# Kernel optimization log

Measured on AMD Instinct MI355X. Metric: run time of the kernel, lower is better.

## Reference

```python
import jax, jax.numpy as jnp
from jax import lax
import numpy as np

D_MODEL = 1024
BATCH = 16
SEQ = 4096
DEPTH = 2
DEC_BATCH = 32
DEC_SEQ = 64
PAST_LEN = 4096

CHUNK = 64
N_MIXERS = 2
N_POOL_LAYERS = (DEPTH + 1) // 2
N_GDN_LAYERS = DEPTH // 2
EPS = 1e-6

POOL_EXPAND = 2
POOL_WIDTH = POOL_EXPAND * D_MODEL
POOL_WINDOWS = (2, 4, 8, 16)
N_POOL_GROUPS = len(POOL_WINDOWS)
POOL_GROUP_DIM = POOL_WIDTH // N_POOL_GROUPS
POOL_BUF = max(POOL_WINDOWS) - 1

GDN_HEAD_DIM = 128
GDN_QK_HEADS = D_MODEL // GDN_HEAD_DIM
GDN_V_HEADS = 2 * GDN_QK_HEADS
GDN_KEY_DIM = GDN_QK_HEADS * GDN_HEAD_DIM
GDN_VALUE_DIM = GDN_V_HEADS * GDN_HEAD_DIM
GDN_CONV_DIM = 2 * GDN_KEY_DIM + GDN_VALUE_DIM
GDN_CONV_WIDTH = 4
GDN_IN_DIM = GDN_CONV_DIM + GDN_VALUE_DIM + 2 * GDN_V_HEADS


def _rmsnorm(x, gain):
    xf = x.astype(jnp.float32)
    r = lax.rsqrt(jnp.mean(xf * xf, axis=-1, keepdims=True) + EPS)
    return xf * r * gain.astype(jnp.float32)


def _l2norm(x):
    xf = x.astype(jnp.float32)
    return xf * lax.rsqrt(jnp.sum(xf * xf, axis=-1, keepdims=True) + EPS)


def _pool_mixer(h, buf, start, w_in, w_group, scale, w_out):
    bsz, seqlen, _ = h.shape
    proj = h @ w_in
    u, z = proj[..., :POOL_WIDTH], proj[..., POOL_WIDTH:]
    ext = jnp.concatenate([buf.astype(u.dtype), u], axis=1)
    cs = jnp.cumsum(ext.astype(jnp.float32), axis=1)
    cs = jnp.pad(cs, ((0, 0), (1, 0), (0, 0)))
    pos = (start + jnp.arange(seqlen)).astype(jnp.float32)
    p = POOL_BUF
    pooled = []
    for gi, w in enumerate(POOL_WINDOWS):
        lo, hi = gi * POOL_GROUP_DIM, (gi + 1) * POOL_GROUP_DIM
        wsum = cs[:, p + 1:p + 1 + seqlen, lo:hi] - cs[:, p + 1 - w:p + 1 - w + seqlen, lo:hi]
        cnt = jnp.minimum(pos + 1.0, float(w))
        pooled.append(wsum / cnt[None, :, None])
    pooled = jnp.concatenate(pooled, axis=-1)
    d = (pooled - u.astype(jnp.float32)).reshape(bsz, seqlen, N_POOL_GROUPS, POOL_GROUP_DIM)
    y = jnp.einsum('blgc,gcd->blgd', d, w_group.astype(jnp.float32)).reshape(bsz, seqlen, POOL_WIDTH)
    y = y * scale.astype(jnp.float32) * jax.nn.silu(z.astype(jnp.float32))
    out = y.astype(h.dtype) @ w_out
    return out, ext[:, -POOL_BUF:]


def _chunked_gated_delta(q, k, v, g, beta, s0):
    bsz, seqlen, nh, dk = q.shape
    dv = v.shape[-1]
    c = min(CHUNK, seqlen)
    n = seqlen // c
    f32 = jnp.float32

    def blk(t):
        return t.astype(f32).reshape(bsz, n, c, nh, t.shape[-1]).transpose(0, 3, 1, 2, 4)

    qb, kb_, vb = blk(q), blk(k), blk(v)
    gb = g.astype(f32).reshape(bsz, n, c, nh).transpose(0, 3, 1, 2)
    bb = beta.astype(f32).reshape(bsz, n, c, nh).transpose(0, 3, 1, 2)
    gc = jnp.cumsum(gb, axis=-1)
    idx = jnp.arange(c)
    incl = idx[:, None] >= idx[None, :]
    strict = idx[:, None] > idx[None, :]
    diff = gc[..., :, None] - gc[..., None, :]
    decay = jnp.where(incl, jnp.exp(jnp.where(incl, diff, 0.0)), 0.0)
    kbeta = kb_ * bb[..., None]
    lmat = jnp.where(strict, jnp.einsum('bhncd,bhnjd->bhncj', kbeta, kb_) * decay, 0.0)
    rhs = jnp.concatenate([vb * bb[..., None], kbeta * jnp.exp(gc)[..., None]], axis=-1)
    sol = lax.linalg.triangular_solve(lmat, rhs, left_side=True, lower=True, unit_diagonal=True)
    value, kcd = sol[..., :dv], sol[..., dv:]
    aqk = jnp.einsum('bhncd,bhnjd->bhncj', qb, kb_) * decay
    qdec = qb * jnp.exp(gc)[..., None]
    glast = gc[..., -1]
    kdec = kb_ * jnp.exp(glast[..., None] - gc)[..., None]
    xs = tuple(jnp.moveaxis(t, 2, 0) for t in (value, kcd, aqk, qdec, kdec, glast))

    def step(s, inp):
        val, kc, a, qd, kd, gl = inp
        v_new = val - jnp.einsum('bhcd,bhde->bhce', kc, s)
        o = jnp.einsum('bhcd,bhde->bhce', qd, s) + jnp.einsum('bhcj,bhje->bhce', a, v_new)
        s = s * jnp.exp(gl)[..., None, None] + jnp.einsum('bhcd,bhce->bhde', kd, v_new)
        return s, o

    s_fin, o = lax.scan(step, s0.astype(f32), xs)
    o = o.transpose(1, 0, 3, 2, 4).reshape(bsz, seqlen, nh, dv)
    return o, s_fin


def _gdn_mixer(h, conv_buf, s0, w_in, conv_w, a_log, dt_bias, norm_w, w_out):
    bsz, seqlen, _ = h.shape
    proj = h @ w_in
    o1 = GDN_CONV_DIM
    o2 = o1 + GDN_VALUE_DIM
    o3 = o2 + GDN_V_HEADS
    qkv, z, a, b = proj[..., :o1], proj[..., o1:o2], proj[..., o2:o3], proj[..., o3:]
    ext = jnp.concatenate([conv_buf.astype(qkv.dtype), qkv], axis=1)
    conv = ext[:, 0:seqlen] * conv_w[0]
    for t in range(1, GDN_CONV_WIDTH):
        conv = conv + ext[:, t:t + seqlen] * conv_w[t]
    conv = jax.nn.silu(conv)
    q = conv[..., :GDN_KEY_DIM].reshape(bsz, seqlen, GDN_QK_HEADS, GDN_HEAD_DIM)
    k = conv[..., GDN_KEY_DIM:2 * GDN_KEY_DIM].reshape(bsz, seqlen, GDN_QK_HEADS, GDN_HEAD_DIM)
    v = conv[..., 2 * GDN_KEY_DIM:].reshape(bsz, seqlen, GDN_V_HEADS, GDN_HEAD_DIM)
    rep = GDN_V_HEADS // GDN_QK_HEADS
    q = jnp.repeat(_l2norm(q) * GDN_HEAD_DIM ** -0.5, rep, axis=2)
    k = jnp.repeat(_l2norm(k), rep, axis=2)
    beta = jax.nn.sigmoid(b.astype(jnp.float32))
    g = -jnp.exp(a_log.astype(jnp.float32)) * jax.nn.softplus(a.astype(jnp.float32) + dt_bias.astype(jnp.float32))
    o, s_new = _chunked_gated_delta(q, k, v, g, beta, s0)
    zg = jax.nn.silu(z.astype(jnp.float32)).reshape(bsz, seqlen, GDN_V_HEADS, GDN_HEAD_DIM)
    o = _rmsnorm(o, norm_w) * zg
    out = o.reshape(bsz, seqlen, GDN_VALUE_DIM).astype(h.dtype) @ w_out
    return out, ext[:, -(GDN_CONV_WIDTH - 1):], s_new


def _trunk(x, c, pool_bufs, conv_bufs, rec_states, start,
           norm_gain, ada_w, ada_b, pool_w_in, pool_w_group, pool_scale, pool_w_out,
           gdn_w_in, gdn_conv_w, gdn_a_log, gdn_dt_bias, gdn_norm_w, gdn_w_out, final_gain):
    new_pool, new_conv, new_rec = [], [], []
    for i in range(DEPTH):
        mod = jax.nn.silu(c) @ ada_w[i] + ada_b[i]
        shift, scale, gate = jnp.split(mod, 3, axis=-1)
        h = (_rmsnorm(x, norm_gain[i]) * (1.0 + scale[:, None, :]) + shift[:, None, :]).astype(x.dtype)
        j = i // N_MIXERS
        if i % N_MIXERS == 0:
            out, buf = _pool_mixer(h, pool_bufs[j], start, pool_w_in[j], pool_w_group[j],
                                   pool_scale[j], pool_w_out[j])
            new_pool.append(buf)
        else:
            out, cbuf, s_new = _gdn_mixer(h, conv_bufs[j], rec_states[j], gdn_w_in[j], gdn_conv_w[j],
                                          gdn_a_log[j], gdn_dt_bias[j], gdn_norm_w[j], gdn_w_out[j])
            new_conv.append(cbuf)
            new_rec.append(s_new)
        x = x + gate[:, None, :] * out
    y = _rmsnorm(x, final_gain).astype(x.dtype)
    return y, jnp.stack(new_pool), jnp.stack(new_conv), jnp.stack(new_rec)


def setup_inputs(seed: int = 0) -> dict:
    key = jax.random.key(seed)
    ks = jax.random.split(key, 24)
    f32 = jnp.float32

    def nrm(k, shape, s):
        return jax.random.normal(k, shape, f32) * s

    dt = jnp.exp(jax.random.uniform(ks[17], (N_GDN_LAYERS, GDN_V_HEADS), f32, np.log(0.001), np.log(0.1)))
    return {
        'x_prompt': nrm(ks[0], (BATCH, SEQ, D_MODEL), 1.0),
        'x_sample': nrm(ks[1], (DEC_BATCH, DEC_SEQ, D_MODEL), 1.0),
        'c_prompt': nrm(ks[2], (BATCH, D_MODEL), 1.0),
        'c_sample': nrm(ks[3], (DEC_BATCH, D_MODEL), 1.0),
        'state_pool': nrm(ks[4], (N_POOL_LAYERS, DEC_BATCH, POOL_BUF, POOL_WIDTH), 1.0),
        'state_conv': nrm(ks[5], (N_GDN_LAYERS, DEC_BATCH, GDN_CONV_WIDTH - 1, GDN_CONV_DIM), 1.0),
        'state_rec': nrm(ks[6], (N_GDN_LAYERS, DEC_BATCH, GDN_V_HEADS, GDN_HEAD_DIM, GDN_HEAD_DIM), GDN_HEAD_DIM ** -0.5),
        'norm_gain': 1.0 + nrm(ks[7], (DEPTH, D_MODEL), 0.05),
        'ada_w': nrm(ks[8], (DEPTH, D_MODEL, 3 * D_MODEL), 0.5 * D_MODEL ** -0.5),
        'ada_b': nrm(ks[9], (DEPTH, 3 * D_MODEL), 0.02),
        'pool_w_in': nrm(ks[10], (N_POOL_LAYERS, D_MODEL, 2 * POOL_WIDTH), D_MODEL ** -0.5),
        'pool_w_group': nrm(ks[11], (N_POOL_LAYERS, N_POOL_GROUPS, POOL_GROUP_DIM, POOL_GROUP_DIM), POOL_GROUP_DIM ** -0.5),
        'pool_scale': 1.0 + nrm(ks[12], (N_POOL_LAYERS, POOL_WIDTH), 0.1),
        'pool_w_out': nrm(ks[13], (N_POOL_LAYERS, POOL_WIDTH, D_MODEL), POOL_WIDTH ** -0.5),
        'gdn_w_in': nrm(ks[14], (N_GDN_LAYERS, D_MODEL, GDN_IN_DIM), D_MODEL ** -0.5),
        'gdn_conv_w': nrm(ks[15], (N_GDN_LAYERS, GDN_CONV_WIDTH, GDN_CONV_DIM), 0.5),
        'gdn_a_log': jnp.log(jax.random.uniform(ks[16], (N_GDN_LAYERS, GDN_V_HEADS), f32, 1.0, 16.0)),
        'gdn_dt_bias': jnp.log(jnp.expm1(dt)),
        'gdn_norm_w': 1.0 + nrm(ks[18], (N_GDN_LAYERS, GDN_HEAD_DIM), 0.05),
        'gdn_w_out': nrm(ks[19], (N_GDN_LAYERS, GDN_VALUE_DIM, D_MODEL), GDN_VALUE_DIM ** -0.5),
        'final_gain': 1.0 + nrm(ks[20], (D_MODEL,), 0.05),
    }


def reference(x_prompt, x_sample, c_prompt, c_sample, state_pool, state_conv, state_rec,
              norm_gain, ada_w, ada_b, pool_w_in, pool_w_group, pool_scale, pool_w_out,
              gdn_w_in, gdn_conv_w, gdn_a_log, gdn_dt_bias, gdn_norm_w, gdn_w_out, final_gain):
    nb = x_prompt.shape[0]
    zero_pool = jnp.zeros((N_POOL_LAYERS, nb, POOL_BUF, POOL_WIDTH), x_prompt.dtype)
    zero_conv = jnp.zeros((N_GDN_LAYERS, nb, GDN_CONV_WIDTH - 1, GDN_CONV_DIM), x_prompt.dtype)
    zero_rec = jnp.zeros((N_GDN_LAYERS, nb, GDN_V_HEADS, GDN_HEAD_DIM, GDN_HEAD_DIM), jnp.float32)
    y_prompt, pool_p, conv_p, rec_p = _trunk(
        x_prompt, c_prompt, zero_pool, zero_conv, zero_rec, 0,
        norm_gain, ada_w, ada_b, pool_w_in, pool_w_group, pool_scale, pool_w_out,
        gdn_w_in, gdn_conv_w, gdn_a_log, gdn_dt_bias, gdn_norm_w, gdn_w_out, final_gain)
    y_sample, pool_s, conv_s, rec_s = _trunk(
        x_sample, c_sample, state_pool, state_conv, state_rec, PAST_LEN,
        norm_gain, ada_w, ada_b, pool_w_in, pool_w_group, pool_scale, pool_w_out,
        gdn_w_in, gdn_conv_w, gdn_a_log, gdn_dt_bias, gdn_norm_w, gdn_w_out, final_gain)
    return (y_prompt, y_sample, pool_p, conv_p, rec_p, pool_s, conv_s, rec_s)
```

## Files before the change

kernel.hip:

```cpp
#include <hip/hip_runtime.h>
#include <hip/hip_cooperative_groups.h>
#include <cstdio>
namespace cg = cooperative_groups;

#define LAS __attribute__((address_space(3)))
typedef unsigned short bf16_t;
typedef short bf16x8 __attribute__((ext_vector_type(8)));
typedef short bf16x4 __attribute__((ext_vector_type(4)));
typedef float f32x4 __attribute__((ext_vector_type(4)));
typedef unsigned u32x4 __attribute__((ext_vector_type(4)));
typedef unsigned u32x2 __attribute__((ext_vector_type(2)));

constexpr int DM = 1024, TP = 65536, TS = 2048, T = TP + TS, NSEQ = 48, NCHUNK = T / 64;
constexpr int NT = 512, LDS_BYTES = 147456;
constexpr float EPS = 1e-6f;

constexpr size_t SZ_BIG = (size_t)T * 2048 * 2;
constexpr size_t WS_W1T = 0;
constexpr size_t WS_WGT = WS_W1T + (size_t)4096 * 1024 * 2;
constexpr size_t WS_W2T = WS_WGT + (size_t)2048 * 512 * 2;
constexpr size_t WS_W3T = WS_W2T + (size_t)1024 * 2048 * 2;
constexpr size_t WS_W4T = WS_W3T + (size_t)6400 * 1024 * 2;
constexpr size_t WS_MOD = WS_W4T + (size_t)1024 * 2048 * 2;
constexpr size_t WS_AB = WS_MOD + (size_t)2 * 48 * 3072 * 4;
// ... 115 lines not shown
            PG8_WAIT_L(8); PG8_BAR; PG8_WAIT_L(0); PG8_MMA(0, 0, At, B0); PG8_BAR; PG8_SCHED;
            PG8_LDB(B1, 0, 1); PG8_STAGE(PG8_SB(0, 0), b2, voffB);
            PG8_BAR; PG8_WAIT_L(0); PG8_MMA(0, 1, At, B1); PG8_BAR;
            PG8_LDA(At, 0, 1); PG8_STAGE(PG8_SA(0, 0), a2, voffA);
            PG8_BAR; PG8_WAIT_L(0); PG8_MMA(1, 0, At, B0); PG8_BAR; PG8_SCHED;
            PG8_STAGE(PG8_SB(0, 1), b2 + hsB, voffB);
            PG8_WAIT_V(6); PG8_BAR; PG8_MMA(1, 1, At, B1); PG8_BAR;
            PG8_LDB(B0, 1, 0); PG8_SCHED; PG8_LDA(At, 1, 0); PG8_STAGE(PG8_SA(0, 1), a2 + hsA, voffA);
            PG8_WAIT_L(8); PG8_BAR; PG8_WAIT_L(0); PG8_MMA(0, 0, At, B0); PG8_BAR; PG8_SCHED;
            PG8_LDB(B1, 1, 1); PG8_STAGE(PG8_SB(1, 0), b3, voffB);
            PG8_BAR; PG8_WAIT_L(0); PG8_MMA(0, 1, At, B1); PG8_BAR;
            PG8_LDA(At, 1, 1); PG8_STAGE(PG8_SA(1, 0), a3, voffA);
            PG8_BAR; PG8_WAIT_L(0); PG8_MMA(1, 0, At, B0); PG8_BAR; PG8_SCHED;
            PG8_STAGE(PG8_SB(1, 1), b3 + hsB, voffB);
            PG8_WAIT_V(6); PG8_BAR; PG8_MMA(1, 1, At, B1); PG8_BAR;
        }
        E(acc, cur, wr, wc, fr, fq);
        if (!has_next) break;
#pragma unroll
        for (int a = 0; a < 2; ++a)
#pragma unroll
            for (int b = 0; b < 2; ++b)
#pragma unroll
                for (int m = 0; m < 4; ++m)
#pragma unroll
                    for (int n = 0; n < 2; ++n) acc[a][b][m][n] = (f32x4){0.f, 0.f, 0.f, 0.f};
        cur = nxt; cA = nA; cB = nB; ++ui;
    }
    PG8_WAIT_V(0);
    if (wr == 0) PG8_BAR;
    PG8_BAR;
#undef PG8_SA
#undef PG8_SB
#undef PG8_STAGE
#undef PG8_LDA
#undef PG8_LDB
#undef PG8_MMA
#undef PG8_WAIT_V
#undef PG8_WAIT_L
#undef PG8_BAR
#undef PG8_SCHED
#undef PG8_APTR
#undef PG8_BPTR
}

struct EpiL0In {
    static constexpr bool PERM = true;
    bf16_t* U; bf16_t* SZ;
    __device__ __forceinline__ void operator()(const f32x4 (&acc)[2][2][4][2], const Unit& u, int wr, int wc, int fr, int fq) const {
        const int row0 = u.pm * BM + wr * 64 + fr; const bool isz = u.pn >= 8;
        bf16_t* base = isz ? SZ : U; const int col0 = (isz ? u.pn - 8 : u.pn) * BM + wc * 32 + 8 * fq;
#pragma unroll
        for (int ai = 0; ai < 2; ++ai)
#pragma unroll
            for (int m = 0; m < 4; ++m) { bf16_t* rowp = base + (size_t)(row0 + ai * HALF + m * 16) * 2048 + col0;
#pragma unroll
                for (int bj = 0; bj < 2; ++bj) { f32x4 v0 = acc[ai][bj][m][0], v1 = acc[ai][bj][m][1];
                    if (isz) {
#pragma unroll
                        for (int j = 0; j < 4; ++j) { v0[j] = silu_f(v0[j]); v1[j] = silu_f(v1[j]); } }
                    u32x4 w; w.x = cvt_pk_bf16(v0[0], v0[1]); w.y = cvt_pk_bf16(v0[2], v0[3]); w.z = cvt_pk_bf16(v1[0], v1[1]); w.w = cvt_pk_bf16(v1[2], v1[3]);
                    *(u32x4*)(rowp + bj * HALF) = w; } }
    }
};
struct EpiGrp {
    static constexpr bool PERM = true;
    bf16_t* YY; const bf16_t* SZ; const float* scale;
    __device__ __forceinline__ void operator()(const f32x4 (&acc)[2][2][4][2], const Unit& u, int wr, int wc, int fr, int fq) const {
        const int row0 = u.pm * BM + wr * 64 + fr; const int col0 = u.pn * BM + wc * 32 + 8 * fq;
        f32x4 sc[2][2];
#pragma unroll
        for (int bj = 0; bj < 2; ++bj) { sc[bj][0] = *(const f32x4*)(scale + col0 + bj * HALF); sc[bj][1] = *(const f32x4*)(scale + col0 + bj * HALF + 4); }
#pragma unroll
        for (int ai = 0; ai < 2; ++ai)
#pragma unroll
            for (int m = 0; m < 4; ++m) { const size_t off = (size_t)(row0 + ai * HALF + m * 16) * 2048 + col0;
#pragma unroll
                for (int bj = 0; bj < 2; ++bj) { const u32x4 z = *(const u32x4*)(SZ + off + bj * HALF); float zf[8]; unpack8(z, zf);
                    const f32x4 v0 = acc[ai][bj][m][0] * sc[bj][0], v1 = acc[ai][bj][m][1] * sc[bj][1];
                    u32x4 w; w.x = cvt_pk_bf16(v0[0] * zf[0], v0[1] * zf[1]); w.y = cvt_pk_bf16(v0[2] * zf[2], v0[3] * zf[3]); w.z = cvt_pk_bf16(v1[0] * zf[4], v1[1] * zf[5]); w.w = cvt_pk_bf16(v1[2] * zf[6], v1[3] * zf[7]);
                    *(u32x4*)(YY + off + bj * HALF) = w; } }
    }
};
struct EpiRes {
    static constexpr bool PERM = false;
    const float* base_lo; const float* base_hi; float* OUT; const float* gate;
    __device__ __forceinline__ void operator()(const f32x4 (&acc)[2][2][4][2], const Unit& u, int wr, int wc, int fr, int fq) const {
        const int row0 = u.pm * BM + wr * 64 + fr, col0 = u.pn * BM + wc * 32 + 4 * fq;
#pragma unroll
        for (int ai = 0; ai < 2; ++ai)
#pragma unroll
            for (int m = 0; m < 4; ++m) { const int row = row0 + ai * HALF + m * 16; const float* gp = gate + (size_t)seq_of_row(row) * 3072 + col0;
                const float* bp = (row < TP ? base_lo + (size_t)row * 1024 : base_hi + (size_t)(row - TP) * 1024) + col0; float* op = OUT + (size_t)row * 1024 + col0;
#pragma unroll
                for (int bj = 0; bj < 2; ++bj)
#pragma unroll
                    for (int n = 0; n < 2; ++n) { const f32x4 gv = *(const f32x4*)(gp + bj * HALF + n * 16); const f32x4 bs = *(const f32x4*)(bp + bj * HALF + n * 16);
                        *(f32x4*)(op + bj * HALF + n * 16) = bs + gv * acc[ai][bj][m][n]; } }
    }
};
struct EpiL1In {
    static constexpr bool PERM = true;
    bf16_t* QKV; bf16_t* STASH; float* AB;
    __device__ __forceinline__ void operator()(const f32x4 (&acc)[2][2][4][2], const Unit& u, int wr, int wc, int fr, int fq) const {
        const int row0 = u.pm * BM + wr * 64 + fr;
        if (u.pn < 16) {
            const int col0 = u.pn * BM + wc * 32 + 8 * fq;
#pragma unroll
            for (int ai = 0; ai < 2; ++ai)
#pragma unroll
                for (int m = 0; m < 4; ++m) { const int row = row0 + ai * HALF + m * 16; bf16_t* rowp = QKV + (size_t)row * 4096 + col0; const int rl = row & 63;
#pragma unroll
                    for (int bj = 0; bj < 2; ++bj) { const f32x4 v0 = acc[ai][bj][m][0], v1 = acc[ai][bj][m][1];
                        u32x4 w; w.x = cvt_pk_bf16(v0[0], v0[1]); w.y = cvt_pk_bf16(v0[2], v0[3]); w.z = cvt_pk_bf16(v1[0], v1[1]); w.w = cvt_pk_bf16(v1[2], v1[3]);
                        *(u32x4*)(rowp + bj * HALF) = w;
                        if (rl >= 61) *(u32x4*)(STASH + ((size_t)(row >> 6) * 3 + (rl - 61)) * 4096 + col0 + bj * HALF) = w; } }
        } else if (wc == 0) {
#pragma unroll
            for (int ai = 0; ai < 2; ++ai)
#pragma unroll
                for (int m = 0; m < 4; ++m) { const int row = row0 + ai * HALF + m * 16; float* rowp = AB + (size_t)row * 32 + 8 * fq;
                    *(f32x4*)(rowp) = acc[ai][0][m][0]; *(f32x4*)(rowp + 4) = acc[ai][0][m][1]; }
        }
    }
};
struct EpiZ {
    static constexpr bool PERM = true;
    bf16_t* QKV;
    __device__ __forceinline__ void operator()(const f32x4 (&acc)[2][2][4][2], const Unit& u, int wr, int wc, int fr, int fq) const {
        const int row0 = u.pm * BM + wr * 64 + fr; const int col0 = 2048 + u.pn * BM + wc * 32 + 8 * fq;
#pragma unroll
        for (int ai = 0; ai < 2; ++ai)
#pragma unroll
            for (int m = 0; m < 4; ++m) { bf16_t* rowp = QKV + (size_t)(row0 + ai * HALF + m * 16) * 4096 + col0;
#pragma unroll
                for (int bj = 0; bj < 2; ++bj) { const u32x4 o = *(const u32x4*)(rowp + bj * HALF); float of[8]; unpack8(o, of);
                    const f32x4 v0 = acc[ai][bj][m][0], v1 = acc[ai][bj][m][1];
                    u32x4 w; w.x = cvt_pk_bf16(of[0] * silu_f(v0[0]), of[1] * silu_f(v0[1])); w.y = cvt_pk_bf16(of[2] * silu_f(v0[2]), of[3] * silu_f(v0[3]));
                    w.z = cvt_pk_bf16(of[4] * silu_f(v1[0]), of[5] * silu_f(v1[1])); w.w = cvt_pk_bf16(of[6] * silu_f(v1[2]), of[7] * silu_f(v1[3]));
                    *(u32x4*)(rowp + bj * HALF) = w; } }
    }
};
struct EpiNull {
    static constexpr bool PERM = true;
    float* sink;
    __device__ __forceinline__ void operator()(const f32x4 (&acc)[2][2][4][2], const Unit& u, int wr, int wc, int fr, int fq) const {
        float t = 0.f;
#pragma unroll
        for (int ai = 0; ai < 2; ++ai)
#pragma unroll
            for (int bj = 0; bj < 2; ++bj)
#pragma unroll
                for (int m = 0; m < 4; ++m)
#pragma unroll
                    for (int n = 0; n < 2; ++n) t += acc[ai][bj][m][n][0] + acc[ai][bj][m][n][1] + acc[ai][bj][m][n][2] + acc[ai][bj][m][n][3];
        if (t == 12345.678f) sink[0] = t;
    }
};
}

__device__ void transpose_tile(const float* src, int ld_src, int k0, int ncol0, int ncols_valid, bf16_t* dst, int ld_dst, int dst_row0, float* tile) {
    const int tid = threadIdx.x;
    { const int r = tid >> 4, c4 = (tid & 15) * 4;
#pragma unroll
        for (int i = 0; i < 2; ++i) { const int row = r + 32 * i; f32x4 v = (f32x4){0.f, 0.f, 0.f, 0.f};
            if (ncol0 + c4 < ncols_valid) v = *(const f32x4*)(src + (size_t)(k0 + row) * ld_src + ncol0 + c4);
            tile[row * 65 + c4 + 0] = v[0]; tile[row * 65 + c4 + 1] = v[1]; tile[row * 65 + c4 + 2] = v[2]; tile[row * 65 + c4 + 3] = v[3]; } }
    __syncthreads();
    { const int n = tid >> 3, k8 = (tid & 7) * 8; float f[8];
#pragma unroll
        for (int j = 0; j < 8; ++j) f[j] = tile[(k8 + j) * 65 + n];
        *(u32x4*)(dst + (size_t)(dst_row0 + n) * ld_dst + k0 + k8) = pack8(f); }
    __syncthreads();
}
__device__ void phase_prep(const Params& p, unsigned char* lds_g) {
    float* tile = (float*)lds_g;
    bf16_t* W1t = (bf16_t*)(p.ws + WS_W1T); bf16_t* Wgt = (bf16_t*)(p.ws + WS_WGT); bf16_t* W2t = (bf16_t*)(p.ws + WS_W2T); bf16_t* W3t = (bf16_t*)(p.ws + WS_W3T); bf16_t* W4t = (bf16_t*)(p.ws + WS_W4T);
    float* mod = (float*)(p.ws + WS_MOD);
    const int tid = threadIdx.x;
    constexpr int N_MOD = 288, N_W1 = 1024, N_WG = 256, N_W2 = 512, N_W3 = 1600, N_W4 = 512, N_ALL = N_MOD + N_W1 + N_WG + N_W2 + N_W3 + N_W4;
    for (int it = blockIdx.x; it < N_ALL; it += gridDim.x) {
        int i = it;
        if (i < N_MOD) {
            const int colchunk = i % 48, rg = i / 48; const int col = colchunk * 128 + (tid & 127), ksl = tid >> 7, layer = col / 3072, cc = col % 3072;
            for (int idx = tid; idx < 8192; idx += NT) { const int k = idx >> 3, r = idx & 7, row = rg * 8 + r;
                const float cv = row < 16 ? p.c_prompt[row * 1024 + k] : p.c_sample[(row - 16) * 1024 + k]; tile[idx] = silu_f(cv); }
            __syncthreads();
            float a[8];
#pragma unroll
            for (int r = 0; r < 8; ++r) a[r] = 0.f;
            const float* wp = p.ada_w + (size_t)layer * 1024 * 3072 + (size_t)(ksl * 256) * 3072 + cc; const float* tp = tile + ksl * 256 * 8;
#pragma unroll 16
            for (int k = 0; k < 256; ++k) { const float w = wp[(size_t)k * 3072]; const f32x4 s0 = *(const f32x4*)(tp + k * 8), s1 = *(const f32x4*)(tp + k * 8 + 4);
                a[0] += w * s0[0]; a[1] += w * s0[1]; a[2] += w * s0[2]; a[3] += w * s0[3]; a[4] += w * s1[0]; a[5] += w * s1[1]; a[6] += w * s1[2]; a[7] += w * s1[3]; }
            __syncthreads();
#pragma unroll
            for (int r = 0; r < 8; ++r) tile[(ksl * 8 + r) * 128 + (tid & 127)] = a[r];
            __syncthreads();
            if (tid < 128) { const float bias = p.ada_b[layer * 3072 + cc];
#pragma unroll
                for (int r = 0; r < 8; ++r) mod[((size_t)layer * 48 + rg * 8 + r) * 3072 + cc] = tile[r * 128 + tid] + tile[(8 + r) * 128 + tid] + tile[(16 + r) * 128 + tid] + tile[(24 + r) * 128 + tid] + bias; }
            __syncthreads();
            continue;
        }
        i -= N_MOD;
        if (i < N_W1) { const int kt = i & 15, ntile = i >> 4; transpose_tile(p.pool_w_in, 4096, kt * 64, ntile * 64, 4096, W1t, 1024, ntile * 64, tile); continue; }
        i -= N_W1;
        if (i < N_WG) { const int g = i >> 6, r = i & 63, kt = r & 7, ntile = r >> 3; transpose_tile(p.pool_w_group + (size_t)g * 512 * 512, 512, kt * 64, ntile * 64, 512, Wgt + (size_t)g * 512 * 512, 512, ntile * 64, tile); continue; }
        i -= N_WG;
        if (i < N_W2) { const int kt = i & 31, ntile = i >> 5; transpose_tile(p.pool_w_out, 1024, kt * 64, ntile * 64, 1024, W2t, 2048, ntile * 64, tile); continue; }
        i -= N_W2;
        if (i < N_W3) { const int kt = i & 15, ntile = i >> 4; const int n0 = ntile * 64;
            const int src0 = n0 < 4096 ? n0 : (n0 < 4352 ? 6144 + (n0 - 4096) : 4096 + (n0 - 4352));
            const int valid = (n0 >= 4096 && n0 < 4352) ? 6176 : 1 << 30;
            transpose_tile(p.gdn_w_in, 6176, kt * 64, src0, valid, W3t, 1024, n0, tile); continue; }
        i -= N_W3;
        { const int kt = i & 31, ntile = i >> 5; transpose_tile(p.gdn_w_out, 1024, kt * 64, ntile * 64, 1024, W4t, 2048, ntile * 64, tile); }
    }
}

constexpr int NR = 4;
__device__ void phase_norm_mod(const float* x_lo, const float* x_hi, const float* gain, const float* modl, bf16_t* H) {
    const int lane = threadIdx.x & 63, wid = threadIdx.x >> 6;
    for (int rp = blockIdx.x * 8 + wid; rp < T / NR; rp += gridDim.x * 8) {
        f32x4 v[NR][4]; float ss[NR];
#pragma unroll
        for (int q = 0; q < NR; ++q) { const int row = rp * NR + q; const float* xr = row < TP ? x_lo + (size_t)row * 1024 : x_hi + (size_t)(row - TP) * 1024;
#pragma unroll
            for (int j = 0; j < 4; ++j) v[q][j] = *(const f32x4*)(xr + j * 256 + lane * 4); }
#pragma unroll
        for (int q = 0; q < NR; ++q) { float a = 0.f;
#pragma unroll
            for (int j = 0; j < 4; ++j) a += v[q][j][0] * v[q][j][0] + v[q][j][1] * v[q][j][1] + v[q][j][2] * v[q][j][2] + v[q][j][3] * v[q][j][3];
#pragma unroll
            for (int o = 32; o >= 1; o >>= 1) a += __shfl_xor(a, o);
            ss[q] = a; }
#pragma unroll
        for (int q = 0; q < NR; ++q) { const int row = rp * NR + q; const float r = rsqrtf(ss[q] * (1.0f / 1024.0f) + EPS);
            const float* ms = modl + (size_t)seq_of_row(row) * 3072;
#pragma unroll
            for (int j = 0; j < 4; ++j) { const int c = j * 256 + lane * 4; const f32x4 gn = *(const f32x4*)(gain + c), sh = *(const f32x4*)(ms + c), sc = *(const f32x4*)(ms + 1024 + c);
                const f32x4 o = v[q][j] * r * gn * (sc + 1.0f) + sh; u32x2 w; w.x = cvt_pk_bf16(o[0], o[1]); w.y = cvt_pk_bf16(o[2], o[3]); *(u32x2*)(H + (size_t)row * 1024 + c) = w; } }
    }
}
__device__ void phase_norm_final(const float* X, const float* gain, float* out) {
    const int lane = threadIdx.x & 63, wid = threadIdx.x >> 6;
    for (int rp = blockIdx.x * 8 + wid; rp < T / NR; rp += gridDim.x * 8) {
        f32x4 v[NR][4]; float ss[NR];
#pragma unroll
        for (int q = 0; q < NR; ++q) { const float* xr = X + (size_t)(rp * NR + q) * 1024;
#pragma unroll
            for (int j = 0; j < 4; ++j) v[q][j] = *(const f32x4*)(xr + j * 256 + lane * 4); }
#pragma unroll
        for (int q = 0; q < NR; ++q) { float a = 0.f;
#pragma unroll
            for (int j = 0; j < 4; ++j) a += v[q][j][0] * v[q][j][0] + v[q][j][1] * v[q][j][1] + v[q][j][2] * v[q][j][2] + v[q][j][3] * v[q][j][3];
#pragma unroll
            for (int o = 32; o >= 1; o >>= 1) a += __shfl_xor(a, o);
            ss[q] = a; }
#pragma unroll
        for (int q = 0; q < NR; ++q) { const float r = rsqrtf(ss[q] * (1.0f / 1024.0f) + EPS);
#pragma unroll
            for (int j = 0; j < 4; ++j) { const int c = j * 256 + lane * 4; const f32x4 gn = *(const f32x4*)(gain + c); __builtin_nontemporal_store(v[q][j] * r * gn, (f32x4*)(out + (size_t)(rp * NR + q) * 1024 + c)); } }
    }
}

struct SeqInfo { int sq, lc, seq_t0; bool sample, last; };
__device__ __forceinline__ SeqInfo chunk_info(int chunk) { SeqInfo s; if (chunk < 1024) { s.sq = chunk >> 6; s.lc = chunk & 63; s.seq_t0 = s.sq * 4096; s.sample = false; s.last = (s.lc == 63); } else { const int cs = chunk - 1024; s.sq = 16 + cs; s.lc = 0; s.seq_t0 = TP + cs * 64; s.sample = true; s.last = true; } return s; }
__device__ __forceinline__ void pool_fetch(const bf16_t* U, const float* spool, const SeqInfo& si, int pos, int c, float (&f)[8]) {
    if (pos >= 0) { const u32x4 w = *(const u32x4*)(U + (size_t)(si.seq_t0 + pos) * 2048 + c); unpack8(w, f); }
    else if (si.sample) { const float* sp = spool + ((size_t)(si.sq - 16) * 15 + 15 + pos) * 2048 + c; const f32x4 a = *(const f32x4*)sp, b = *(const f32x4*)(sp + 4);
        f[0] = a[0]; f[1] = a[1]; f[2] = a[2]; f[3] = a[3]; f[4] = b[0]; f[5] = b[1]; f[6] = b[2]; f[7] = b[3]; }
    else {
#pragma unroll
        for (int j = 0; j < 8; ++j) f[j] = 0.f; }
}
template <int W>
__device__ __forceinline__ void pool_fast(const Params& p, const bf16_t* U, bf16_t* D, const SeqInfo& si, int g, int col8, int rs) {
    const int c = g * 512 + col8 * 8; const int p0 = si.lc * 64 + rs * 8;
    u32x4 raw[W + 7];
#pragma unroll
    for (int k = 0; k < W + 7; ++k) { const int pos = p0 - (W - 1) + k; raw[k] = pos >= 0 ? *(const u32x4*)(U + (size_t)(si.seq_t0 + pos) * 2048 + c) : (u32x4){0u, 0u, 0u, 0u}; }
    float s[8], cur[8], old[8];
#pragma unroll
    for (int j = 0; j < 8; ++j) s[j] = 0.f;
#pragma unroll
    for (int k = 0; k < W - 1; ++k) { unpack8(raw[k], cur);
#pragma unroll
        for (int j = 0; j < 8; ++j) s[j] += cur[j]; }
#pragma unroll
    for (int i = 0; i < 8; ++i) { const int pos = p0 + i; unpack8(raw[W - 1 + i], cur);
        if (i > 0) { unpack8(raw[i - 1], old);
#pragma unroll
            for (int j = 0; j < 8; ++j) s[j] -= old[j]; }
#pragma unroll
        for (int j = 0; j < 8; ++j) s[j] += cur[j];
        const float inv = 1.0f / fminf((float)(pos + 1), (float)W);
        float d[8];
#pragma unroll
        for (int j = 0; j < 8; ++j) d[j] = s[j] * inv - cur[j];
        *(u32x4*)(D + (size_t)(si.seq_t0 + pos) * 2048 + c) = pack8(d);
        const int rl = rs * 8 + i;
        if (si.last && rl >= 49) { float* op = p.out + O_POOL_P + ((size_t)si.sq * 15 + (rl - 49)) * 2048 + c;
            *(f32x4*)op = (f32x4){cur[0], cur[1], cur[2], cur[3]}; *(f32x4*)(op + 4) = (f32x4){cur[4], cur[5], cur[6], cur[7]}; }
    }
}
__device__ void phase_pool(const Params& p) {
    const bf16_t* U = (const bf16_t*)(p.ws + WS_R1); bf16_t* D = (bf16_t*)(p.ws + WS_R3);
    const int tid = threadIdx.x, col8 = tid & 63, rs = tid >> 6;
    for (int it = blockIdx.x; it < NCHUNK * 4; it += gridDim.x) {
        const int chunk = it >> 2, g = it & 3, w = 2 << g; const SeqInfo si = chunk_info(chunk);
        if (!si.sample) {
            if (g == 0) pool_fast<2>(p, U, D, si, g, col8, rs); else if (g == 1) pool_fast<4>(p, U, D, si, g, col8, rs); else if (g == 2) pool_fast<8>(p, U, D, si, g, col8, rs); else pool_fast<16>(p, U, D, si, g, col8, rs);
            continue;
        }
        const int c = g * 512 + col8 * 8; const int p0 = si.lc * 64 + rs * 8;
        float s[8], cur[8], old[8];
#pragma unroll
        for (int j = 0; j < 8; ++j) s[j] = 0.f;
        for (int q = p0 - w + 1; q < p0; ++q) { pool_fetch(U, p.state_pool, si, q, c, cur);
#pragma unroll
            for (int j = 0; j < 8; ++j) s[j] += cur[j]; }
#pragma unroll 1
        for (int i = 0; i < 8; ++i) { const int pos = p0 + i;
            pool_fetch(U, p.state_pool, si, pos, c, cur);
            if (i > 0) { pool_fetch(U, p.state_pool, si, pos - w, c, old);
#pragma unroll
                for (int j = 0; j < 8; ++j) s[j] -= old[j]; }
#pragma unroll
            for (int j = 0; j < 8; ++j) s[j] += cur[j];
            const float inv = 1.0f / (float)w;
            float d[8];
#pragma unroll
            for (int j = 0; j < 8; ++j) d[j] = s[j] * inv - cur[j];
            *(u32x4*)(D + (size_t)(si.seq_t0 + pos) * 2048 + c) = pack8(d);
            const int rl = rs * 8 + i;
            if (rl >= 49) { float* op = p.out + O_POOL_S + ((size_t)(si.sq - 16) * 15 + (rl - 49)) * 2048 + c;
                *(f32x4*)op = (f32x4){cur[0], cur[1], cur[2], cur[3]}; *(f32x4*)(op + 4) = (f32x4){cur[4], cur[5], cur[6], cur[7]}; }
        }
    }
}

__device__ void phase_conv(const Params& p) {
    bf16_t* QKV = (bf16_t*)(p.ws + WS_R1); const bf16_t* STASH = (const bf16_t*)(p.ws + WS_STASH); const float* AB = (const float*)(p.ws + WS_AB);
    float* GC = (float*)(p.ws + WS_GC); float* BETA = (float*)(p.ws + WS_BETA);
    const int tid = threadIdx.x, stream = tid >> 7, ct = tid & 127, lane = tid & 63, wid = tid >> 6;
// ... 256 lines not shown
#undef J2_LOAD
#undef J2_STORE
#undef J2_FRAG
}


#define XB_TMO      128
#define XB_XCNT(j)  (256  + 64 * (j))
#define XB_XSUB(j)  (1280 + 64 * (j))
#define XB_XGEN(j)  (2304 + 64 * (j))
#define XB_TOP      3328
#define XB_TOPGEN   3392
#define XCD_BAR_WORDS 3456
#define XB_SPIN_CAP (1u << 18)
__device__ __forceinline__ unsigned xb_ld(unsigned* p)              { return __hip_atomic_load(p, __ATOMIC_RELAXED, __HIP_MEMORY_SCOPE_AGENT); }
__device__ __forceinline__ unsigned xb_add(unsigned* p, unsigned v) { return __hip_atomic_fetch_add(p, v, __ATOMIC_RELAXED, __HIP_MEMORY_SCOPE_AGENT); }
__device__ __forceinline__ unsigned xb_xcc_id() { return (unsigned)__builtin_amdgcn_s_getreg((3 << 11) | 20) & 0xFu; }
#define XB_SPIN(cond, bar) do { unsigned _sp = 0; while (cond) { __builtin_amdgcn_s_sleep(1); \
    if ((++_sp & 255u) == 0u) { if (xb_ld(&(bar)[XB_TMO])) break; if (_sp > XB_SPIN_CAP) { atomicAdd(&(bar)[XB_TMO], 1u); break; } } } } while (0)
struct XcdBarrier { unsigned* bar; unsigned x; volatile LAS unsigned* st; };
__device__ __forceinline__ XcdBarrier xcd_barrier_post(unsigned* bar, volatile LAS unsigned* st) {
    XcdBarrier b; b.bar = bar; b.x = xb_xcc_id(); b.st = st;
    if (threadIdx.x == 0) (void)xb_add(&bar[XB_XCNT(b.x)], 1u);
    return b;
}
__device__ __forceinline__ void xcd_barrier_complete(unsigned* bar, unsigned x, unsigned& nloc, unsigned& nx) {
    const unsigned G = gridDim.x * gridDim.y * gridDim.z;
    unsigned sum, cnt, mine, sp = 0u;
    for (;;) {
        sum = 0u; cnt = 0u; mine = 0u;
#pragma unroll
        for (unsigned j = 0; j < 16; ++j) { const unsigned c = xb_ld(&bar[XB_XCNT(j)]); sum += c; cnt += (c > 0u) ? 1u : 0u; mine = (j == x) ? c : mine; }
        if (sum == G) break;
        __builtin_amdgcn_s_sleep(1);
        if ((++sp & 255u) == 0u) { if (xb_ld(&bar[XB_TMO])) break; if (sp > XB_SPIN_CAP) { atomicAdd(&bar[XB_TMO], 1u); break; } }
    }
    nloc = mine > 0u ? mine : 1u; nx = cnt > 0u ? cnt : 1u;
}
__device__ __forceinline__ void xcd_barrier(const XcdBarrier& b) {
    asm volatile("s_waitcnt vmcnt(0)" ::: "memory");
    __syncthreads();
    if (threadIdx.x == 0) {
        unsigned* bar = b.bar;
        __builtin_amdgcn_s_waitcnt(0);
        unsigned nloc = b.st[0], nx = b.st[1];
        if (nloc == 0u) { xcd_barrier_complete(bar, b.x, nloc, nx); b.st[0] = nloc; b.st[1] = nx; }
        const unsigned old = xb_add(&bar[XB_XSUB(b.x)], 1u);
        const unsigned gen = old / nloc;
        if (old + 1u == (gen + 1u) * nloc) {
            __builtin_amdgcn_fence(__ATOMIC_RELEASE, "agent");
            asm volatile("s_waitcnt vmcnt(0)" ::: "memory");
            const unsigned og = xb_add(&bar[XB_TOP], 1u);
            const unsigned tg = og / nx;
            if (og + 1u == (tg + 1u) * nx) xb_add(&bar[XB_TOPGEN], 1u);
            else XB_SPIN(xb_ld(&bar[XB_TOPGEN]) == tg, bar);
            __builtin_amdgcn_fence(__ATOMIC_ACQUIRE, "agent");
            xb_add(&bar[XB_XGEN(b.x)], 1u);
            asm volatile("s_waitcnt vmcnt(0)" ::: "memory");
        } else {
            XB_SPIN(xb_ld(&bar[XB_XGEN(b.x)]) == gen, bar);
            __builtin_amdgcn_fence(__ATOMIC_ACQUIRE, "agent");
            asm volatile("s_waitcnt vmcnt(0)" ::: "memory");
        }
    }
    __syncthreads();
}

constexpr int N_PHASES = 14;
#ifndef PH_MASK
#define PH_MASK 0x3fff
#endif
#define PH_ON(n) (((PH_MASK) >> (n)) & 1)
#ifndef REP_MASK
#define REP_MASK 0
#endif
#define REP_ON(n) (((REP_MASK) >> (n)) & 1)
__global__ void __launch_bounds__(NT, 2) mega(Params p, int ph_lo, int ph_hi, int rep_mask) {
    extern __shared__ __attribute__((aligned(16))) unsigned char lds[];
    LAS unsigned char* ldsl = (LAS unsigned char*)lds;
    cg::grid_group grid = cg::this_grid();
    unsigned char* ws = p.ws;
    bf16_t* W1t = (bf16_t*)(ws + WS_W1T); bf16_t* Wgt = (bf16_t*)(ws + WS_WGT); bf16_t* W2t = (bf16_t*)(ws + WS_W2T); bf16_t* W3t = (bf16_t*)(ws + WS_W3T); bf16_t* W4t = (bf16_t*)(ws + WS_W4T);
    float* mod = (float*)(ws + WS_MOD); bf16_t* H = (bf16_t*)(ws + WS_H); bf16_t* R1 = (bf16_t*)(ws + WS_R1); bf16_t* R2 = (bf16_t*)(ws + WS_R2); bf16_t* R3 = (bf16_t*)(ws + WS_R3);
    float* X1 = (float*)(ws + WS_R3);
    const int G = gridDim.x, bid = blockIdx.x;
    volatile LAS unsigned* xst = (volatile LAS unsigned*)(ldsl + LDS_BYTES - 16);
    if (threadIdx.x == 0) { xst[0] = 0u; xst[1] = 0u; }
    __syncthreads();
    const XcdBarrier xb = xcd_barrier_post((unsigned*)(ws + WS_BAR), xst);
#define IN(k) (ph_lo <= (k) && (k) < ph_hi)
#define SEAM(k) do { if (IN(k) && IN((k) + 1)) { if (ph_lo < 0) grid.sync(); else xcd_barrier(xb); } } while (0)
    if (PH_ON(0) && IN(0)) { phase_prep(p, lds); }
    SEAM(0);
    if (PH_ON(1) && IN(1)) { phase_norm_mod(p.x_prompt, p.x_sample, p.norm_gain, mod, H); }
    SEAM(1);
    if (PH_ON(2) && IN(2)) { { pg8::Gemm g{H, W1t, T, 4096, 1024, 1024, 1024, 0, 0}; pg8::StaticOrder S; S.init(T, 4096, G, bid); pg8::EpiL0In E{R1, R2}; pg8::gemm_phase(ldsl, g, S, E); } }
    SEAM(2);
    if (PH_ON(3) && IN(3)) { phase_pool(p); }
    SEAM(3);
    if (PH_ON(4) && IN(4)) { { pg8::Gemm g{R3, Wgt, T, 2048, 512, 2048, 512, 2, 1024}; pg8::StaticOrder S; S.init(T, 2048, G, bid); pg8::EpiGrp E{R1, R2, p.pool_scale}; pg8::gemm_phase(ldsl, g, S, E); } }
    SEAM(4);
    if (PH_ON(5) && IN(5)) { { pg8::Gemm g{R1, W2t, T, 1024, 2048, 2048, 2048, 0, 0}; pg8::StaticOrder S; S.init(T, 1024, G, bid); pg8::EpiRes E{p.x_prompt, p.x_sample, X1, mod + 2048}; pg8::gemm_phase(ldsl, g, S, E); } }
    SEAM(5);
    if (PH_ON(6) && IN(6)) { phase_norm_mod(X1, X1 + (size_t)TP * 1024, p.norm_gain + 1024, mod + 48 * 3072, H); }
    SEAM(6);
    if (PH_ON(7) && IN(7)) { { pg8::Gemm g{H, W3t, T, 4352, 1024, 1024, 1024, 0, 0}; pg8::StaticOrder S; S.init(T, 4352, G, bid); pg8::EpiL1In E{R1, (bf16_t*)(ws + WS_STASH), (float*)(ws + WS_AB)}; pg8::gemm_phase(ldsl, g, S, E); } }
    SEAM(7);
    if (PH_ON(8) && IN(8)) { phase_conv(p); }
    SEAM(8);
    if (PH_ON(9) && IN(9)) { phase_j1(p, lds); }
    SEAM(9);
    if (PH_ON(10) && IN(10)) { phase_j2(p, lds, false); }
    SEAM(10);
    if (PH_ON(11) && IN(11)) { { pg8::Gemm g{H, W3t + (size_t)4352 * 1024, T, 2048, 1024, 1024, 1024, 0, 0}; pg8::StaticOrder S; S.init(T, 2048, G, bid); pg8::EpiZ E{R1}; pg8::gemm_phase(ldsl, g, S, E); } }
    SEAM(11);
    if (PH_ON(12) && IN(12)) { { pg8::Gemm g{R1 + 2048, W4t, T, 1024, 2048, 4096, 2048, 0, 0}; pg8::StaticOrder S; S.init(T, 1024, G, bid); pg8::EpiRes E{X1, X1 + (size_t)TP * 1024, X1, mod + 48 * 3072 + 2048}; pg8::gemm_phase(ldsl, g, S, E); } }
    SEAM(12);
    if (PH_ON(13) && IN(13)) { phase_norm_final(X1, p.final_gain, p.out + O_Y); }
    SEAM(13);
#undef IN
#undef SEAM
}

#ifndef MK_ONE_LAUNCH
#define MK_ONE_LAUNCH 1
#endif
extern "C" void kernel_launch(void* const* d_in, const int* in_sizes, int n_in, void* d_out, int out_size, void* d_ws, size_t ws_size, hipStream_t stream) {
    static int grid = 0;
    if (grid == 0) {
        if (ws_size < WS_END) { fprintf(stderr, "kernel_launch: workspace too small: %zu < %zu\n", ws_size, (size_t)WS_END); grid = -1; return; }
        int dev = 0, cus = 0, per_cu = 0;
        hipGetDevice(&dev); hipDeviceGetAttribute(&cus, hipDeviceAttributeMultiprocessorCount, dev);
        if (hipFuncSetAttribute((const void*)mega, hipFuncAttributeMaxDynamicSharedMemorySize, LDS_BYTES) != hipSuccess) { fprintf(stderr, "kernel_launch: hipFuncSetAttribute failed\n"); grid = -1; return; }
        if (hipOccupancyMaxActiveBlocksPerMultiprocessor(&per_cu, (const void*)mega, NT, LDS_BYTES) != hipSuccess || per_cu < 1) { fprintf(stderr, "kernel_launch: occupancy query gave %d\n", per_cu); per_cu = 1; }
        (void)hipGetLastError();
        grid = cus * per_cu;
    }
    if (grid < 0) return;
    Params p{};
    p.x_prompt = (const float*)d_in[0]; p.x_sample = (const float*)d_in[1]; p.c_prompt = (const float*)d_in[2]; p.c_sample = (const float*)d_in[3];
    p.state_pool = (const float*)d_in[4]; p.state_conv = (const float*)d_in[5]; p.state_rec = (const float*)d_in[6];
    p.norm_gain = (const float*)d_in[7]; p.ada_w = (const float*)d_in[8]; p.ada_b = (const float*)d_in[9];
    p.pool_w_in = (const float*)d_in[10]; p.pool_w_group = (const float*)d_in[11]; p.pool_scale = (const float*)d_in[12]; p.pool_w_out = (const float*)d_in[13];
    p.gdn_w_in = (const float*)d_in[14]; p.gdn_conv_w = (const float*)d_in[15]; p.gdn_a_log = (const float*)d_in[16]; p.gdn_dt_bias = (const float*)d_in[17]; p.gdn_norm_w = (const float*)d_in[18]; p.gdn_w_out = (const float*)d_in[19];
    p.final_gain = (const float*)d_in[20];
    p.out = (float*)d_out; p.ws = (unsigned char*)d_ws;
    if (hipMemsetAsync((unsigned char*)d_ws + WS_BAR, 0, 16384, stream) != hipSuccess) { fprintf(stderr, "kernel_launch: memset of barrier words failed\n"); return; }
#if MK_ONE_LAUNCH
    int lo = 0, hi = N_PHASES, rep = REP_MASK; void* args[] = {&p, &lo, &hi, &rep};
    hipError_t e = hipLaunchCooperativeKernel((const void*)mega, dim3(grid), dim3(NT), args, LDS_BYTES, stream);
    if (e != hipSuccess) fprintf(stderr, "cooperative launch failed: %s (grid %d)\n", hipGetErrorString(e), grid);
#else
    for (int ph = 0; ph < N_PHASES; ++ph) { hipLaunchKernelGGL(mega, dim3(grid), dim3(NT), LDS_BYTES, stream, p, ph, ph + 1, 0); }
#endif
}
```

Before: 4.513 ms.

## Store inter-layer residual stream in bf16 instead of fp32

The residual stream X1 between the two layers is now kept in bf16 instead of fp32, and the residual-add epilogue writes bf16 using the permuted column layout with per-sequence gate values loaded once. New bf16 norm phases (modulated and final) read 8 bf16 values per lane. This halves residual read and write traffic across several phases, at the cost of rounding the residual to bf16, which may raise numerical error relative to the reference.

```diff
diff --git a/kernel.hip b/kernel.hip
--- a/kernel.hip
+++ b/kernel.hip
@@ -221,21 +221,27 @@
                     *(u32x4*)(YY + off + bj * HALF) = w; } }
     }
 };
-struct EpiRes {
-    static constexpr bool PERM = false;
-    const float* base_lo; const float* base_hi; float* OUT; const float* gate;
+template <bool BASE_BF16> struct EpiRes {
+    static constexpr bool PERM = true;
+    const float* base_lo; const float* base_hi; const bf16_t* base_b; bf16_t* OUT; const float* gate;
     __device__ __forceinline__ void operator()(const f32x4 (&acc)[2][2][4][2], const Unit& u, int wr, int wc, int fr, int fq) const {
-        const int row0 = u.pm * BM + wr * 64 + fr, col0 = u.pn * BM + wc * 32 + 4 * fq;
-#pragma unroll
-        for (int ai = 0; ai < 2; ++ai)
-#pragma unroll
-            for (int m = 0; m < 4; ++m) { const int row = row0 + ai * HALF + m * 16; const float* gp = gate + (size_t)seq_of_row(row) * 3072 + col0;
-                const float* bp = (row < TP ? base_lo + (size_t)row * 1024 : base_hi + (size_t)(row - TP) * 1024) + col0; float* op = OUT + (size_t)row * 1024 + col0;
-#pragma unroll
-                for (int bj = 0; bj < 2; ++bj)
-#pragma unroll
-                    for (int n = 0; n < 2; ++n) { const f32x4 gv = *(const f32x4*)(gp + bj * HALF + n * 16); const f32x4 bs = *(const f32x4*)(bp + bj * HALF + n * 16);
-                        *(f32x4*)(op + bj * HALF + n * 16) = bs + gv * acc[ai][bj][m][n]; } }
+        const int row0 = u.pm * BM + wr * 64 + fr, col0 = u.pn * BM + wc * 32 + 8 * fq;
+#pragma unroll
+        for (int ai = 0; ai < 2; ++ai) {
+            const float* gp = gate + (size_t)seq_of_row(u.pm * BM + ai * HALF + wr * 64) * 3072 + col0;
+            f32x4 gv[2][2];
+#pragma unroll
+            for (int bj = 0; bj < 2; ++bj) { gv[bj][0] = *(const f32x4*)(gp + bj * HALF); gv[bj][1] = *(const f32x4*)(gp + bj * HALF + 4); }
+#pragma unroll
+            for (int m = 0; m < 4; ++m) { const int row = row0 + ai * HALF + m * 16; bf16_t* op = OUT + (size_t)row * 1024 + col0;
+#pragma unroll
+                for (int bj = 0; bj < 2; ++bj) { float bs[8];
+                    if (BASE_BF16) unpack8(*(const u32x4*)(base_b + (size_t)row * 1024 + col0 + bj * HALF), bs);
+                    else { const float* bp = (row < TP ? base_lo + (size_t)row * 1024 : base_hi + (size_t)(row - TP) * 1024) + col0 + bj * HALF; const f32x4 b0 = *(const f32x4*)bp, b1 = *(const f32x4*)(bp + 4);
+                        bs[0] = b0[0]; bs[1] = b0[1]; bs[2] = b0[2]; bs[3] = b0[3]; bs[4] = b1[0]; bs[5] = b1[1]; bs[6] = b1[2]; bs[7] = b1[3]; }
+                    const f32x4 v0 = acc[ai][bj][m][0] * gv[bj][0], v1 = acc[ai][bj][m][1] * gv[bj][1];
+                    u32x4 w; w.x = cvt_pk_bf16(bs[0] + v0[0], bs[1] + v0[1]); w.y = cvt_pk_bf16(bs[2] + v0[2], bs[3] + v0[3]); w.z = cvt_pk_bf16(bs[4] + v1[0], bs[5] + v1[1]); w.w = cvt_pk_bf16(bs[6] + v1[2], bs[7] + v1[3]);
+                    *(u32x4*)(op + bj * HALF) = w; } } }
     }
 };
 struct EpiL1In {
@@ -382,25 +388,37 @@
                 const f32x4 o = v[q][j] * r * gn * (sc + 1.0f) + sh; u32x2 w; w.x = cvt_pk_bf16(o[0], o[1]); w.y = cvt_pk_bf16(o[2], o[3]); *(u32x2*)(H + (size_t)row * 1024 + c) = w; } }
     }
 }
-__device__ void phase_norm_final(const float* X, const float* gain, float* out) {
+template <int MODE>
+__device__ void phase_norm_b(const bf16_t* X, const float* gain, const float* modl, bf16_t* H, float* out) {
+    constexpr int NRB = 8;
     const int lane = threadIdx.x & 63, wid = threadIdx.x >> 6;
-    for (int rp = blockIdx.x * 8 + wid; rp < T / NR; rp += gridDim.x * 8) {
-        f32x4 v[NR][4]; float ss[NR];
-#pragma unroll
-        for (int q = 0; q < NR; ++q) { const float* xr = X + (size_t)(rp * NR + q) * 1024;
-#pragma unroll
-            for (int j = 0; j < 4; ++j) v[q][j] = *(const f32x4*)(xr + j * 256 + lane * 4); }
-#pragma unroll
-        for (int q = 0; q < NR; ++q) { float a = 0.f;
-#pragma unroll
-            for (int j = 0; j < 4; ++j) a += v[q][j][0] * v[q][j][0] + v[q][j][1] * v[q][j][1] + v[q][j][2] * v[q][j][2] + v[q][j][3] * v[q][j][3];
+    for (int rp = blockIdx.x * 8 + wid; rp < T / NRB; rp += gridDim.x * 8) {
+        u32x4 raw[NRB][2]; float ss[NRB];
+#pragma unroll
+        for (int q = 0; q < NRB; ++q) { const bf16_t* xr = X + (size_t)(rp * NRB + q) * 1024;
+#pragma unroll
+            for (int j = 0; j < 2; ++j) raw[q][j] = *(const u32x4*)(xr + j * 512 + lane * 8); }
+#pragma unroll
+        for (int q = 0; q < NRB; ++q) { float a = 0.f;
+#pragma unroll
+            for (int j = 0; j < 2; ++j) { float f[8]; unpack8(raw[q][j], f);
+#pragma unroll
+                for (int e = 0; e < 8; ++e) a += f[e] * f[e]; }
 #pragma unroll
             for (int o = 32; o >= 1; o >>= 1) a += __shfl_xor(a, o);
             ss[q] = a; }
 #pragma unroll
-        for (int q = 0; q < NR; ++q) { const float r = rsqrtf(ss[q] * (1.0f / 1024.0f) + EPS);
-#pragma unroll
-            for (int j = 0; j < 4; ++j) { const int c = j * 256 + lane * 4; const f32x4 gn = *(const f32x4*)(gain + c); __builtin_nontemporal_store(v[q][j] * r * gn, (f32x4*)(out + (size_t)(rp * NR + q) * 1024 + c)); } }
+        for (int q = 0; q < NRB; ++q) { const int row = rp * NRB + q; const float r = rsqrtf(ss[q] * (1.0f / 1024.0f) + EPS);
+#pragma unroll
+            for (int j = 0; j < 2; ++j) { const int c = j * 512 + lane * 8; float f[8], o[8]; unpack8(raw[q][j], f);
+                const f32x4 g0 = *(const f32x4*)(gain + c), g1 = *(const f32x4*)(gain + c + 4);
+                if (MODE == 0) { const float* ms = modl + (size_t)seq_of_row(row) * 3072; const f32x4 sh0 = *(const f32x4*)(ms + c), sh1 = *(const f32x4*)(ms + c + 4), sc0 = *(const f32x4*)(ms + 1024 + c), sc1 = *(const f32x4*)(ms + 1024 + c + 4);
+#pragma unroll
+                    for (int e = 0; e < 4; ++e) { o[e] = f[e] * r * g0[e] * (sc0[e] + 1.0f) + sh0[e]; o[4 + e] = f[4 + e] * r * g1[e] * (sc1[e] + 1.0f) + sh1[e]; }
+                    *(u32x4*)(H + (size_t)row * 1024 + c) = pack8(o); }
+                else { __builtin_nontemporal_store((f32x4){f[0] * r * g0[0], f[1] * r * g0[1], f[2] * r * g0[2], f[3] * r * g0[3]}, (f32x4*)(out + (size_t)row * 1024 + c));
+                    __builtin_nontemporal_store((f32x4){f[4] * r * g1[0], f[5] * r * g1[1], f[6] * r * g1[2], f[7] * r * g1[3]}, (f32x4*)(out + (size_t)row * 1024 + c + 4)); } }
+        }
     }
 }
 
@@ -823,7 +841,7 @@
     unsigned char* ws = p.ws;
     bf16_t* W1t = (bf16_t*)(ws + WS_W1T); bf16_t* Wgt = (bf16_t*)(ws + WS_WGT); bf16_t* W2t = (bf16_t*)(ws + WS_W2T); bf16_t* W3t = (bf16_t*)(ws + WS_W3T); bf16_t* W4t = (bf16_t*)(ws + WS_W4T);
     float* mod = (float*)(ws + WS_MOD); bf16_t* H = (bf16_t*)(ws + WS_H); bf16_t* R1 = (bf16_t*)(ws + WS_R1); bf16_t* R2 = (bf16_t*)(ws + WS_R2); bf16_t* R3 = (bf16_t*)(ws + WS_R3);
-    float* X1 = (float*)(ws + WS_R3);
+    bf16_t* X1b = (bf16_t*)(ws + WS_R3);
     const int G = gridDim.x, bid = blockIdx.x;
     volatile LAS unsigned* xst = (volatile LAS unsigned*)(ldsl + LDS_BYTES - 16);
     if (threadIdx.x == 0) { xst[0] = 0u; xst[1] = 0u; }
@@ -841,9 +859,9 @@
     SEAM(3);
     if (PH_ON(4) && IN(4)) { { pg8::Gemm g{R3, Wgt, T, 2048, 512, 2048, 512, 2, 1024}; pg8::StaticOrder S; S.init(T, 2048, G, bid); pg8::EpiGrp E{R1, R2, p.pool_scale}; pg8::gemm_phase(ldsl, g, S, E); } }
     SEAM(4);
-    if (PH_ON(5) && IN(5)) { { pg8::Gemm g{R1, W2t, T, 1024, 2048, 2048, 2048, 0, 0}; pg8::StaticOrder S; S.init(T, 1024, G, bid); pg8::EpiRes E{p.x_prompt, p.x_sample, X1, mod + 2048}; pg8::gemm_phase(ldsl, g, S, E); } }
+    if (PH_ON(5) && IN(5)) { { pg8::Gemm g{R1, W2t, T, 1024, 2048, 2048, 2048, 0, 0}; pg8::StaticOrder S; S.init(T, 1024, G, bid); pg8::EpiRes<false> E{p.x_prompt, p.x_sample, nullptr, X1b, mod + 2048}; pg8::gemm_phase(ldsl, g, S, E); } }
     SEAM(5);
-    if (PH_ON(6) && IN(6)) { phase_norm_mod(X1, X1 + (size_t)TP * 1024, p.norm_gain + 1024, mod + 48 * 3072, H); }
+    if (PH_ON(6) && IN(6)) { phase_norm_b<0>(X1b, p.norm_gain + 1024, mod + 48 * 3072, H, nullptr); }
     SEAM(6);
     if (PH_ON(7) && IN(7)) { { pg8::Gemm g{H, W3t, T, 4352, 1024, 1024, 1024, 0, 0}; pg8::StaticOrder S; S.init(T, 4352, G, bid); pg8::EpiL1In E{R1, (bf16_t*)(ws + WS_STASH), (float*)(ws + WS_AB)}; pg8::gemm_phase(ldsl, g, S, E); } }
     SEAM(7);
@@ -855,9 +873,9 @@
     SEAM(10);
     if (PH_ON(11) && IN(11)) { { pg8::Gemm g{H, W3t + (size_t)4352 * 1024, T, 2048, 1024, 1024, 1024, 0, 0}; pg8::StaticOrder S; S.init(T, 2048, G, bid); pg8::EpiZ E{R1}; pg8::gemm_phase(ldsl, g, S, E); } }
     SEAM(11);
-    if (PH_ON(12) && IN(12)) { { pg8::Gemm g{R1 + 2048, W4t, T, 1024, 2048, 4096, 2048, 0, 0}; pg8::StaticOrder S; S.init(T, 1024, G, bid); pg8::EpiRes E{X1, X1 + (size_t)TP * 1024, X1, mod + 48 * 3072 + 2048}; pg8::gemm_phase(ldsl, g, S, E); } }
+    if (PH_ON(12) && IN(12)) { { pg8::Gemm g{R1 + 2048, W4t, T, 1024, 2048, 4096, 2048, 0, 0}; pg8::StaticOrder S; S.init(T, 1024, G, bid); pg8::EpiRes<true> E{nullptr, nullptr, X1b, X1b, mod + 48 * 3072 + 2048}; pg8::gemm_phase(ldsl, g, S, E); } }
     SEAM(12);
-    if (PH_ON(13) && IN(13)) { phase_norm_final(X1, p.final_gain, p.out + O_Y); }
+    if (PH_ON(13) && IN(13)) { phase_norm_b<1>(X1b, p.final_gain, nullptr, nullptr, p.out + O_Y); }
     SEAM(13);
 #undef IN
 #undef SEAM
```

New measurement: 4.447 ms. About the same (-1.5%).
